# Performance work log

Hardware: AMD Instinct MI355X
Metric: run time of the kernel (lower is better)

The kernel has to match this reference:

```python
import math
import jax, jax.numpy as jnp
from jax import lax

D_MODEL = 1024
BATCH = 8
SEQ = 2048
DEPTH = 4
DEC_BATCH = 128
DEC_SEQ = 1
PAST_LEN = 16384

N_MIXERS = 3
LAYER_MIXER = tuple(i % N_MIXERS for i in range(DEPTH))
N_RET_LAYERS = LAYER_MIXER.count(0)
N_SSD_LAYERS = LAYER_MIXER.count(1)
N_HG_LAYERS = LAYER_MIXER.count(2)
EPS = 1e-6

RET_HEADS = D_MODEL // 256
RET_QK_DIM = D_MODEL // RET_HEADS
RET_V_DIM = 2 * RET_QK_DIM
RET_CHUNK = 128
ROPE_BASE = 10000.0

SSD_D_INNER = 2 * D_MODEL
SSD_HEAD_DIM = 64
SSD_HEADS = SSD_D_INNER // SSD_HEAD_DIM
SSD_GROUPS = 4
SSD_STATE = 128
SSD_CONV = 4
SSD_CONV_DIM = SSD_D_INNER + 2 * SSD_GROUPS * SSD_STATE
SSD_CHUNK = 128
DT_MIN = 0.001
DT_MAX = 0.1

HG_KEY_DIM = 128
HG_HEADS = D_MODEL // HG_KEY_DIM
HG_VAL_DIM = D_MODEL // HG_HEADS
HG_CHUNK = 64

D_FF = -(-8 * D_MODEL // (3 * 256)) * 256


def _rmsnorm(x, w=None):
    y = x * lax.rsqrt(jnp.mean(x * x, axis=-1, keepdims=True) + EPS)
    return y if w is None else y * w


def _rotary(x, pos):
    half = x.shape[-1] // 2
    inv = 1.0 / (ROPE_BASE ** (jnp.arange(half, dtype=jnp.float32) / half))
    ang = pos.astype(jnp.float32)[:, None] * inv[None, :]
    cos = jnp.cos(ang)[None, :, None, :]
    sin = jnp.sin(ang)[None, :, None, :]
    x1, x2 = x[..., :half], x[..., half:]
    return jnp.concatenate([x1 * cos - x2 * sin, x2 * cos + x1 * sin], axis=-1)


def _chunk_recurrence(q, k, v, log_a, h0, chunk):
    B, L = q.shape[0], q.shape[1]
    c = min(chunk, L)
    n = -(-L // c)
    pad = n * c - L

    def prep(t):
        t = t.astype(jnp.float32)
        if pad:
            t = jnp.pad(t, [(0, 0), (0, pad)] + [(0, 0)] * (t.ndim - 2))
        return jnp.moveaxis(t.reshape((B, n, c) + t.shape[2:]), 1, 0)

    qs, ks, vs, las = prep(q), prep(k), prep(v), prep(log_a)
    mask = jnp.tril(jnp.ones((c, c), dtype=bool))
    per_channel = log_a.ndim == 4

    def step(S, blk):
        qc, kc, vc, ac = blk
        cum = jnp.cumsum(ac, axis=1)
        tot = cum[:, -1]
        seg = cum[:, :, None] - cum[:, None]
        if per_channel:
            dec = jnp.exp(jnp.where(mask[None, :, :, None, None], seg, -jnp.inf))
            scores = jnp.einsum('bihk,bjhk,bijhk->bijh', qc, kc, dec)
            q_in = qc * jnp.exp(cum)
            k_out = kc * jnp.exp(tot[:, None] - cum)
            s_dec = jnp.exp(tot)[..., None]
        else:
            dec = jnp.exp(jnp.where(mask[None, :, :, None], seg, -jnp.inf))
            scores = jnp.einsum('bihk,bjhk->bijh', qc, kc) * dec
            q_in = qc * jnp.exp(cum)[..., None]
            k_out = kc * jnp.exp(tot[:, None] - cum)[..., None]
            s_dec = jnp.exp(tot)[..., None, None]
        o = jnp.einsum('bijh,bjhv->bihv', scores, vc) + jnp.einsum('bihk,bhkv->bihv', q_in, S)
        S = S * s_dec + jnp.einsum('bjhk,bjhv->bhkv', k_out, vc)
        return S, o

    S, o = lax.scan(step, h0.astype(jnp.float32), (qs, ks, vs, las))
    o = jnp.moveaxis(o, 0, 1).reshape((B, n * c) + o.shape[3:])[:, :L]
    return o, S


def _retention(h, pos, state, w_in, w_out):
    B, L, _ = h.shape
    qk = RET_HEADS * RET_QK_DIM
    vd = RET_HEADS * RET_V_DIM
    q, k, v, g = jnp.split(h @ w_in, [qk, 2 * qk, 2 * qk + vd], axis=-1)
    q = _rotary(q.reshape(B, L, RET_HEADS, RET_QK_DIM), pos)
    k = _rotary(k.reshape(B, L, RET_HEADS, RET_QK_DIM), pos) * (RET_QK_DIM ** -0.5)
    v = v.reshape(B, L, RET_HEADS, RET_V_DIM)
    log_gamma = jnp.log1p(-jnp.exp2(-5.0 - jnp.arange(RET_HEADS, dtype=jnp.float32)))
    log_a = jnp.broadcast_to(log_gamma, (B, L, RET_HEADS))
    o, new_state = _chunk_recurrence(q, k, v, log_a, state, RET_CHUNK)
    o = _rmsnorm(o).reshape(B, L, vd)
    return (jax.nn.silu(g) * o) @ w_out, new_state


def _ssd(h, state, conv_buf, w_in, conv_w, conv_b, dt_bias, a_log, d_skip, norm_w, w_out):
    B, L, _ = h.shape
    z, xbc, dt = jnp.split(h @ w_in, [SSD_D_INNER, SSD_D_INNER + SSD_CONV_DIM], axis=-1)
    xpad = jnp.concatenate([conv_buf.astype(jnp.float32), xbc], axis=1)
    conv = conv_b + sum(xpad[:, w:w + L] * conv_w[w] for w in range(SSD_CONV))
    new_buf = xpad[:, L:]
    xbc = jax.nn.silu(conv)
    gn = SSD_GROUPS * SSD_STATE
    xs, bm, cm = jnp.split(xbc, [SSD_D_INNER, SSD_D_INNER + gn], axis=-1)
    dt = jax.nn.softplus(dt + dt_bias)
    a = -jnp.exp(a_log.astype(jnp.float32))
    xs = xs.reshape(B, L, SSD_HEADS, SSD_HEAD_DIM)
    rep = SSD_HEADS // SSD_GROUPS
    bm = jnp.repeat(bm.reshape(B, L, SSD_GROUPS, SSD_STATE), rep, axis=2)
    cm = jnp.repeat(cm.reshape(B, L, SSD_GROUPS, SSD_STATE), rep, axis=2)
    y, new_state = _chunk_recurrence(cm, bm, xs * dt[..., None], dt * a, state, SSD_CHUNK)
    y = y + d_skip[:, None] * xs
    y = y.reshape(B, L, SSD_D_INNER) * jax.nn.silu(z)
    y = _rmsnorm(y.reshape(B, L, SSD_GROUPS, SSD_D_INNER // SSD_GROUPS)).reshape(B, L, SSD_D_INNER) * norm_w
    return y @ w_out, new_state, new_buf


def _hgrn2(h, state, lb, w_in, norm_w, w_out):
    B, L, _ = h.shape
    kd = HG_HEADS * HG_KEY_DIM
    vd = HG_HEADS * HG_VAL_DIM
    q, f, i, g = jnp.split(h @ w_in, [kd, 2 * kd, 2 * kd + vd], axis=-1)
    q = jax.nn.silu(q).reshape(B, L, HG_HEADS, HG_KEY_DIM) * (HG_KEY_DIM ** -0.5)
    f = lb + (1.0 - lb) * jax.nn.sigmoid(f)
    k = (1.0 - f).reshape(B, L, HG_HEADS, HG_KEY_DIM)
    log_a = jnp.log(f).reshape(B, L, HG_HEADS, HG_KEY_DIM)
    v = i.reshape(B, L, HG_HEADS, HG_VAL_DIM)
    o, new_state = _chunk_recurrence(q, k, v, log_a, state, HG_CHUNK)
    o = _rmsnorm(o, norm_w).reshape(B, L, vd) * jax.nn.silu(g)
    return o @ w_out, new_state


def _swiglu(h, w_in, w_out):
    gate, up = jnp.split(h @ w_in, 2, axis=-1)
    return (jax.nn.silu(gate) * up) @ w_out


def _trunk(x, c, pos0, h_ret, h_ssd, conv_buf, h_hg, p):
    B, L, _ = x.shape
    x = x.astype(jnp.float32)
    pos = pos0 + jnp.arange(L, dtype=jnp.int32)
    c_act = jax.nn.silu(c.astype(jnp.float32))
    lb = jnp.cumsum(jax.nn.softmax(p['hg_lb_logits'].astype(jnp.float32), axis=0), axis=0)
    lb = lb - lb[:1]
    new_ret, new_ssd, new_conv, new_hg = [], [], [], []
    for layer in range(DEPTH):
        mod = c_act @ p['w_ada'][layer] + p['b_ada'][layer]
        sh_m, sc_m, g_m, sh_f, sc_f, g_f = [m[:, None, :] for m in jnp.split(mod, 6, axis=-1)]
        h = _rmsnorm(x, p['norm_mix_pre'][layer]) * (1.0 + sc_m) + sh_m
        kind = LAYER_MIXER[layer]
        j = LAYER_MIXER[:layer].count(kind)
        if kind == 0:
            out, s = _retention(h, pos, h_ret[j], p['ret_w_in'][j], p['ret_w_out'][j])
            new_ret.append(s)
        elif kind == 1:
            out, s, buf = _ssd(h, h_ssd[j], conv_buf[j], p['ssd_w_in'][j], p['ssd_conv_w'][j],
                               p['ssd_conv_b'][j], p['ssd_dt_bias'][j], p['ssd_a_log'][j],
                               p['ssd_d'][j], p['ssd_norm'][j], p['ssd_w_out'][j])
            new_ssd.append(s)
            new_conv.append(buf)
        else:
            out, s = _hgrn2(h, h_hg[j], lb[layer], p['hg_w_in'][j], p['hg_norm'][j], p['hg_w_out'][j])
            new_hg.append(s)
        x = x + g_m * _rmsnorm(out, p['norm_mix_post'][layer])
        h = _rmsnorm(x, p['norm_ffn_pre'][layer]) * (1.0 + sc_f) + sh_f
        x = x + g_f * _rmsnorm(_swiglu(h, p['ffn_w_in'][layer], p['ffn_w_out'][layer]), p['norm_ffn_post'][layer])
    return x, jnp.stack(new_ret), jnp.stack(new_ssd), jnp.stack(new_conv), jnp.stack(new_hg)


def setup_inputs(seed: int = 0) -> dict:
    key = jax.random.key(seed)
    keys = iter(jax.random.split(key, 32))

    def nrm(shape, scale):
        return scale * jax.random.normal(next(keys), shape, jnp.float32)

    def gain(shape):
        return 1.0 + nrm(shape, 0.05)

    D = D_MODEL
    ret_in = 2 * RET_HEADS * RET_QK_DIM + 2 * RET_HEADS * RET_V_DIM
    ssd_in = 2 * SSD_D_INNER + 2 * SSD_GROUPS * SSD_STATE + SSD_HEADS
    hg_in = 2 * HG_HEADS * HG_KEY_DIM + 2 * HG_HEADS * HG_VAL_DIM
    dt = jnp.exp(jax.random.uniform(next(keys), (N_SSD_LAYERS, SSD_HEADS), jnp.float32,
                                    math.log(DT_MIN), math.log(DT_MAX)))
    a_log = jnp.log(jax.random.uniform(next(keys), (N_SSD_LAYERS, SSD_HEADS), jnp.float32, 1.0, 16.0))
    return {
        'x_prompt': nrm((BATCH, SEQ, D), 1.0),
        'x_sample': nrm((DEC_BATCH, DEC_SEQ, D), 1.0),
        'c_prompt': nrm((BATCH, D), 1.0),
        'c_sample': nrm((DEC_BATCH, D), 1.0),
        'state_ret': nrm((N_RET_LAYERS, DEC_BATCH, RET_HEADS, RET_QK_DIM, RET_V_DIM), 0.1),
        'state_ssd': nrm((N_SSD_LAYERS, DEC_BATCH, SSD_HEADS, SSD_STATE, SSD_HEAD_DIM), 0.1),
        'state_conv': nrm((N_SSD_LAYERS, DEC_BATCH, SSD_CONV - 1, SSD_CONV_DIM), 1.0),
        'state_hgrn': nrm((N_HG_LAYERS, DEC_BATCH, HG_HEADS, HG_KEY_DIM, HG_VAL_DIM), 0.3),
        'w_ada': nrm((DEPTH, D, 6 * D), 0.5 * D ** -0.5),
        'b_ada': nrm((DEPTH, 6 * D), 0.1),
        'norm_mix_pre': gain((DEPTH, D)),
        'norm_mix_post': gain((DEPTH, D)),
        'norm_ffn_pre': gain((DEPTH, D)),
        'norm_ffn_post': gain((DEPTH, D)),
        'ret_w_in': nrm((N_RET_LAYERS, D, ret_in), D ** -0.5),
        'ret_w_out': nrm((N_RET_LAYERS, RET_HEADS * RET_V_DIM, D), (RET_HEADS * RET_V_DIM) ** -0.5),
        'ssd_w_in': nrm((N_SSD_LAYERS, D, ssd_in), D ** -0.5),
        'ssd_conv_w': nrm((N_SSD_LAYERS, SSD_CONV, SSD_CONV_DIM), SSD_CONV ** -0.5),
        'ssd_conv_b': nrm((N_SSD_LAYERS, SSD_CONV_DIM), 0.02),
        'ssd_dt_bias': dt + jnp.log(-jnp.expm1(-dt)),
        'ssd_a_log': a_log,
        'ssd_d': gain((N_SSD_LAYERS, SSD_HEADS)),
        'ssd_norm': gain((N_SSD_LAYERS, SSD_D_INNER)),
        'ssd_w_out': nrm((N_SSD_LAYERS, SSD_D_INNER, D), SSD_D_INNER ** -0.5),
        'hg_w_in': nrm((N_HG_LAYERS, D, hg_in), D ** -0.5),
        'hg_lb_logits': nrm((DEPTH, HG_HEADS * HG_KEY_DIM), 1.0),
# ... rest of the reference not shown
```

## Files before the change

### kernel.hip

```cpp
#include <hip/hip_runtime.h>
#include <cstdio>
#include <cstdint>
namespace pg8 {
#define PG8_LAS __attribute__((address_space(3)))
typedef unsigned short bf16_t;
typedef short bf16x8 __attribute__((ext_vector_type(8)));
typedef float f32x4 __attribute__((ext_vector_type(4)));
typedef unsigned u32x4 __attribute__((ext_vector_type(4)));
constexpr int BM = 256, BK = 64, HALF = 128, HTB = HALF * BK * 2  , STAGE_BYTES = 8 * HTB, NXCD = 8, WGM = 8;

__host__ __device__ __forceinline__ int lds_byte(int r, int c) { const int st = (r >> 4) * 2 + (c >> 5), rr = r & 15, cc = c & 31, ob = rr * 64 + cc * 2; return st * 1024 + (ob ^ (((ob >> 9) & 1) << 5)); }
__host__ __device__ __forceinline__ void stage_rc(int b, int& R, int& C) { const int st = b / 1024, sb = b % 1024, swz = sb ^ (((sb >> 9) & 1) << 5); R = (st >> 1) * 16 + swz / 64; C = (st & 1) * 32 + (swz % 64) / 2; }
__host__ __device__ __forceinline__ int perm32(int rho) { const int n = rho >> 4, i = rho & 15; return 8 * (i >> 2) + 4 * n + (i & 3); }

struct Unit { int pm, pn; };
struct Gemm { const bf16_t* A; const bf16_t* Bt; int M, N, K; };

struct StaticOrder {
    int nM, nN, nwg, G, c;
    __host__ __device__ void init(int M, int N, int G_, int c_) { nM = M / BM; nN = N / BM; nwg = nM * nN; G = G_; c = c_; }
    __host__ __device__ bool next(int i, Unit& u) const {
        const long L = (long)i * G + c; if (L >= nwg) return false;
        int wgid = (int)L; { const int q = nwg / NXCD, r = nwg % NXCD, xcd = wgid % NXCD, off = wgid / NXCD; wgid = (xcd < r ? xcd * (q + 1) : r * (q + 1) + (xcd - r) * q) + off; }
        const int nig = WGM * nN, gid = wgid / nig, fm = gid * WGM, gsz = (nM - fm) < WGM ? (nM - fm) : WGM;
// ... 428 lines not shown
            const int row = F.tid >> 1, hf = F.tid & 1;
            f32x4 va0 = (f32x4){0.f, 0.f, 0.f, 0.f}, va1 = va0, vb0 = va0, vb1 = va0;
#pragma unroll
            for (int ww = 0; ww < 8; ++ww) { const LAS unsigned char* pr = red + (ww * R + row) * 128;
                va0 += *(const LAS f32x4*)(pr + ((2 * hf) ^ (row & 7)) * 16); va1 += *(const LAS f32x4*)(pr + ((2 * hf + 1) ^ (row & 7)) * 16);
                vb0 += *(const LAS f32x4*)(pr + ((4 + 2 * hf) ^ (row & 7)) * 16); vb1 += *(const LAS f32x4*)(pr + ((5 + 2 * hf) ^ (row & 7)) * 16); }
            if (rg * R + row < nrows) f.emit(rowbase + rg * R + row, ca + hf * 8, cb + hf * 8, va0, va1, vb0, vb1);
        }
    }
    }
    __syncthreads();
}
static_assert(8 * 128 * 128 <= SCR_BYTES, "skinny reduction buffer");

__device__ __forceinline__ int cond_of_row(int row) { return row < MPR ? (row >> 11) : (BP + row - MPR); }
template <int MODE>
__device__ __forceinline__ void resnorm_phase(Frame& F, const float* xp, const float* xs, float* X, const bf16* Y, bf16* H, const float* MOD,
                                              const float* wpost, int goff, const float* wpre, int shoff, int scoff) {
    const int gw = F.vcu * NWAVES + F.wave, NGW = F.G * NWAVES, lane = F.lane;
    for (int row = gw; row < MT; row += NGW) {
        const float* modr = MOD + (size_t)cond_of_row(row) * NMODALL;
        f32x4 x[4];
        if (MODE == 0) {
            const float* src = row < MPR ? xp + (size_t)row * D : xs + (size_t)(row - MPR) * D;
#pragma unroll
            for (int j = 0; j < 4; ++j) x[j] = *(const GAS f32x4*)(src + 4 * lane + 256 * j);
        } else {
            f32x4 y[4]; float ss = 0.f;
#pragma unroll
            for (int j = 0; j < 4; ++j) { x[j] = *(const GAS f32x4*)(X + (size_t)row * D + 4 * lane + 256 * j);
                const v2u yw = *(const GAS v2u*)(Y + (size_t)row * D + 4 * lane + 256 * j);
                y[j] = (f32x4){bflo(yw.x), bfhi(yw.x), bflo(yw.y), bfhi(yw.y)};
                ss += (y[j][0] * y[j][0] + y[j][1] * y[j][1]) + (y[j][2] * y[j][2] + y[j][3] * y[j][3]); }
            const float r1 = rsqrtf(wave_sum(ss) * (1.f / D) + EPS);
#pragma unroll
            for (int j = 0; j < 4; ++j) { const f32x4 g = *(const GAS f32x4*)(modr + goff + 4 * lane + 256 * j), wp = *(const GAS f32x4*)(wpost + 4 * lane + 256 * j);
                x[j] = x[j] + g * (y[j] * r1) * wp; }
        }
#pragma unroll
        for (int j = 0; j < 4; ++j) *(GAS f32x4*)(X + (size_t)row * D + 4 * lane + 256 * j) = x[j];
        if (MODE != 2) {
            float s2 = 0.f;
#pragma unroll
            for (int j = 0; j < 4; ++j) s2 += (x[j][0] * x[j][0] + x[j][1] * x[j][1]) + (x[j][2] * x[j][2] + x[j][3] * x[j][3]);
            const float r2 = rsqrtf(wave_sum(s2) * (1.f / D) + EPS);
#pragma unroll
            for (int j = 0; j < 4; ++j) { const int c = 4 * lane + 256 * j;
                const f32x4 wp = *(const GAS f32x4*)(wpre + c), sc = *(const GAS f32x4*)(modr + scoff + c), sh = *(const GAS f32x4*)(modr + shoff + c);
                const f32x4 h = (x[j] * r2) * wp * (sc + 1.f) + sh;
                *(GAS v2u*)(H + (size_t)row * D + c) = pack4v(h); }
        }
    }
}
template <int MIX>
__device__ __forceinline__ void gatenorm_phase(Frame& F, const bf16* RO, const bf16* GATE, bf16* GO, const float* nw) {
    const int gw = F.vcu * NWAVES + F.wave, NGW = F.G * NWAVES, lane = F.lane;
    constexpr int W = (MIX == 2) ? 1024 : 2048, NJ = W / 512;
    for (int row = gw; row < MT; row += NGW) {
        float u[NJ][8], r[NJ];
#pragma unroll
        for (int j = 0; j < NJ; ++j) {
            const int c = 8 * lane + 512 * j;
            float o[8], g[8];
            unpack8(*(const GAS v4u*)(RO + (size_t)row * W + c), o); unpack8(*(const GAS v4u*)(GATE + (size_t)row * W + c), g);
            float ss = 0.f;
#pragma unroll
            for (int e = 0; e < 8; ++e) {
                if (MIX == 0) { u[j][e] = o[e] * g[e]; ss += o[e] * o[e]; }
                else if (MIX == 1) { u[j][e] = o[e] * g[e]; ss += u[j][e] * u[j][e]; }
                else { u[j][e] = o[e] * g[e]; ss += o[e] * o[e]; }
            }
            if (MIX == 2) r[j] = rsqrtf(grp16_sum(ss) * (1.f / 128.f) + EPS); else r[j] = rsqrtf(wave_sum(ss) * (1.f / 512.f) + EPS);
        }
#pragma unroll
        for (int j = 0; j < NJ; ++j) {
            const int c = 8 * lane + 512 * j;
            float v[8];
#pragma unroll
            for (int e = 0; e < 8; ++e) { float wgt = 1.f; if (MIX == 1) wgt = nw[c + e]; if (MIX == 2) wgt = nw[(c + e) & 127]; v[e] = u[j][e] * r[j] * wgt; }
            *(GAS v4u*)(GO + (size_t)row * W + c) = pack8(v);
        }
    }
}

template <int OFF> __device__ __forceinline__ bf16x8 tr_frag(unsigned addr) {
    s16x4 lo, hi;
    asm volatile("ds_read_b64_tr_b16 %0, %2\n\tds_read_b64_tr_b16 %1, %2 offset:%3\n\ts_waitcnt lgkmcnt(0)" : "=&v"(lo), "=&v"(hi) : "v"(addr), "i"(OFF) : "memory");
    return __builtin_shufflevector(lo, hi, 0, 1, 2, 3, 4, 5, 6, 7);
}
template <int OFF> __device__ __forceinline__ void tr_frag2(unsigned a0, unsigned a1, bf16x8& f0, bf16x8& f1) {
    s16x4 l0, h0, l1, h1;
    asm volatile("ds_read_b64_tr_b16 %0, %4\n\tds_read_b64_tr_b16 %1, %4 offset:%6\n\tds_read_b64_tr_b16 %2, %5\n\tds_read_b64_tr_b16 %3, %5 offset:%6\n\ts_waitcnt lgkmcnt(0)"
                 : "=&v"(l0), "=&v"(h0), "=&v"(l1), "=&v"(h1) : "v"(a0), "v"(a1), "i"(OFF) : "memory");
    f0 = __builtin_shufflevector(l0, h0, 0, 1, 2, 3, 4, 5, 6, 7); f1 = __builtin_shufflevector(l1, h1, 0, 1, 2, 3, 4, 5, 6, 7);
}

template <class Cf, class OutFn>
__device__ __forceinline__ void rec_step(LAS unsigned char* lds, const int w, const int lane, f32x4 (&S)[Cf::KPW][Cf::VS / 16], const LAS float* cum, const OutFn& out, const int tok0) {
    constexpr int C = Cf::C, KD = Cf::KD, VS = Cf::VS, NIT = C / 16, NJT = C / 16, NVT = VS / 16, KSK = KD / 32, KSC = C / 32;
    constexpr int RSK = Cf::RSK, RSV = Cf::RSV, RSP = Cf::RSP;
    constexpr bool CH = Cf::CH;
    const int fr = lane & 15, fq = lane >> 4, q4 = fr >> 2, p4 = fr & 3;
    const unsigned lbase = (unsigned)(size_t)lds;
    constexpr int NP = NIT * NJT, PPW = (NP + 7) / 8;
#pragma unroll
    for (int tt = 0; tt < PPW; ++tt) { const int t = w + 8 * tt;
        if (t < NP) { const int it = t / NJT, jt = t % NJT;
            f32x4 p = (f32x4){0.f, 0.f, 0.f, 0.f};
            if (jt <= it) {
#pragma unroll
                for (int ks = 0; ks < KSK; ++ks) {
                    const bf16x8 a = *(const LAS bf16x8*)(lds + Cf::KA + (16 * jt + fr) * RSK + (32 * ks + 8 * fq) * 2);
                    const bf16x8 b = *(const LAS bf16x8*)(lds + Cf::QA + (16 * it + fr) * RSK + (32 * ks + 8 * fq) * 2);
                    p = MFMA16(a, b, p); }
                const int i = 16 * it + fr;
                if (!CH) { const float ci = cum[i];
#pragma unroll
                    for (int r = 0; r < 4; ++r) { const int j = 16 * jt + 4 * fq + r; const float e = __expf(fminf(ci - cum[j], 0.f)); p[r] = (j <= i) ? p[r] * e : 0.f; } }
                else {
#pragma unroll
                    for (int r = 0; r < 4; ++r) { const int j = 16 * jt + 4 * fq + r; p[r] = (j <= i) ? p[r] : 0.f; } }
            }
            *(LAS v2u*)(lds + Cf::PM + (16 * it + fr) * RSP + (16 * jt + 4 * fq) * 2) = pack4v(p);
        } }
    constexpr int NO = NVT * NIT, OPW = (NO + 7) / 8;
    f32x4 O[OPW];
#pragma unroll
    for (int tt = 0; tt < OPW; ++tt) { const int t = w + 8 * tt; O[tt] = (f32x4){0.f, 0.f, 0.f, 0.f};
        if (t < NO) { const int vt = t / NIT, it = t % NIT; f32x4 o = (f32x4){0.f, 0.f, 0.f, 0.f};
#pragma unroll
            for (int ks = 0; ks < KSK; ++ks) {
                const bf16x8 a = *(const LAS bf16x8*)(lds + Cf::ST + (16 * vt + fr) * RSK + (32 * ks + 8 * fq) * 2);
                const bf16x8 b = *(const LAS bf16x8*)(lds + Cf::QB + (16 * it + fr) * RSK + (32 * ks + 8 * fq) * 2);
                o = MFMA16(a, b, o); }
            if (!CH) o = o * __expf(cum[16 * it + fr]);
            O[tt] = o; } }
#pragma unroll
    for (int ki = 0; ki < Cf::KPW; ++ki) { const int kt = w + 8 * ki;
        if (!CH) { const float d = __expf(cum[C - 1]);
#pragma unroll
            for (int vt = 0; vt < NVT; ++vt) S[ki][vt] = S[ki][vt] * d; }
        else { const LAS float* ds = (const LAS float*)(lds + Cf::DS) + 16 * kt + 4 * fq; const f32x4 d = (f32x4){ds[0], ds[1], ds[2], ds[3]};
#pragma unroll
            for (int vt = 0; vt < NVT; ++vt) S[ki][vt] = S[ki][vt] * d; }
#pragma unroll
        for (int ks = 0; ks < KSC; ++ks) {
            const bf16x8 a = tr_frag<4 * RSK>(lbase + Cf::KB + (32 * ks + 8 * fq + q4) * RSK + (16 * kt + 4 * p4) * 2);
#pragma unroll
            for (int vt = 0; vt < NVT; vt += 2) { bf16x8 b0, b1;
                tr_frag2<4 * RSV>(lbase + Cf::VB + (32 * ks + 8 * fq + q4) * RSV + (16 * vt + 4 * p4) * 2, lbase + Cf::VB + (32 * ks + 8 * fq + q4) * RSV + (16 * (vt + 1) + 4 * p4) * 2, b0, b1);
                S[ki][vt] = MFMA16(a, b0, S[ki][vt]); S[ki][vt + 1] = MFMA16(a, b1, S[ki][vt + 1]); } } }
    __syncthreads();
#pragma unroll
    for (int tt = 0; tt < OPW; ++tt) { const int t = w + 8 * tt;
        if (t < NO) { const int vt = t / NIT, it = t % NIT; f32x4 o = O[tt];
#pragma unroll
            for (int ks = 0; ks < KSC; ++ks) {
                const bf16x8 a = tr_frag<4 * RSV>(lbase + Cf::V + (32 * ks + 8 * fq + q4) * RSV + (16 * vt + 4 * p4) * 2);
                const bf16x8 b = *(const LAS bf16x8*)(lds + Cf::PM + (16 * it + fr) * RSP + (32 * ks + 8 * fq) * 2);
                o = MFMA16(a, b, o); }
            out(tok0 + 16 * it + fr, 16 * it + fr, 16 * vt + 4 * fq, o); } }
#pragma unroll
    for (int ki = 0; ki < Cf::KPW; ++ki) { const int kt = w + 8 * ki;
#pragma unroll
        for (int vt = 0; vt < NVT; ++vt) *(LAS v2u*)(lds + Cf::ST + (16 * vt + fr) * RSK + (16 * kt + 4 * fq) * 2) = pack4v(S[ki][vt]); }
    __syncthreads();
}
template <class Cf> __device__ __forceinline__ void rec_zero_state(Frame& F, f32x4 (&S)[Cf::KPW][Cf::VS / 16]) {
#pragma unroll
    for (int ki = 0; ki < Cf::KPW; ++ki)
#pragma unroll
        for (int vt = 0; vt < Cf::VS / 16; ++vt) S[ki][vt] = (f32x4){0.f, 0.f, 0.f, 0.f};
    for (int o = F.tid * 16; o < Cf::VS * Cf::RSK; o += 512 * 16) *(LAS v4u*)(F.lds + Cf::ST + o) = (v4u){0u, 0u, 0u, 0u};
}
template <class Cf> __device__ __forceinline__ void rec_store_state(Frame& F, const f32x4 (&S)[Cf::KPW][Cf::VS / 16], float* dst, int ldv) {
    const int fr = F.lane & 15, fq = F.lane >> 4;
#pragma unroll
    for (int ki = 0; ki < Cf::KPW; ++ki) { const int kt = F.wave + 8 * ki;
#pragma unroll
        for (int vt = 0; vt < Cf::VS / 16; ++vt)
#pragma unroll
// ... 21 lines not shown
    vr = *(const GAS v4u*)(vg + (size_t)(tid >> 3) * 2048 + (tid & 7) * 8);
    const float vsc = __expf((float)(63 - (tid >> 3)) * lg);
    for (int c = 0; c < SEQ / 64; ++c) {
#pragma unroll
        for (int i = 0; i < 4; ++i) { const int pc = tid + 512 * i, row = pc >> 5, c16 = pc & 31;
            *(LAS v4u*)(F.lds + CfRet::QA + row * 528 + c16 * 16) = qr[i]; *(LAS v4u*)(F.lds + CfRet::KA + row * 528 + c16 * 16) = kr[i]; }
        { const int row = tid >> 3, c16 = tid & 7; *(LAS v4u*)(F.lds + CfRet::V + row * 144 + c16 * 16) = vr;
          float f[8]; unpack8(vr, f);
#pragma unroll
          for (int e = 0; e < 8; ++e) f[e] *= vsc;
          *(LAS v4u*)(F.lds + CfRet::VB + row * 144 + c16 * 16) = pack8(f); }
        if (c + 1 < SEQ / 64) { const size_t r0 = (size_t)(c + 1) * 64;
#pragma unroll
            for (int i = 0; i < 4; ++i) { const int pc = tid + 512 * i, row = pc >> 5, c16 = pc & 31; qr[i] = *(const GAS v4u*)(qg + (r0 + row) * 1024 + c16 * 8); kr[i] = *(const GAS v4u*)(kg + (r0 + row) * 1024 + c16 * 8); }
            vr = *(const GAS v4u*)(vg + (r0 + (tid >> 3)) * 2048 + (tid & 7) * 8); }
        __syncthreads();
        rec_step<CfRet>(F.lds, F.wave, F.lane, S, cum, out, c * 64);
    }
    rec_store_state<CfRet>(F, S, st_out + ((size_t)(b * 4 + h) * 256) * 512 + vs * 64, 512);
}
__device__ __forceinline__ void ret_sample_items(Frame& F, const bf16* Q, const bf16* K, const bf16* V, bf16* RO, const float* st_in, float* st_out) {
    LAS float* qk = (LAS float*)F.lds; LAS float* red = qk + 512;
    const int tid = F.tid, lane = F.lane, w = F.wave;
    for (int item = F.vcu; item < MS * 4; item += F.G) {
        const int bs = item >> 2, h = item & 3; const size_t row = MPR + bs;
        __syncthreads();
        qk[tid] = tid < 256 ? bf2f(Q[row * 1024 + h * 256 + tid]) : bf2f(K[row * 1024 + h * 256 + (tid - 256)]);
        float v[8]; unpack8(*(const GAS v4u*)(V + row * 2048 + h * 512 + 8 * lane), v);
        __syncthreads();
        const float g = 1.f - exp2f(-5.f - (float)h);
        const float* sin = st_in + ((size_t)(bs * 4 + h) * 256) * 512 + 8 * lane; float* sout = st_out + ((size_t)(bs * 4 + h) * 256) * 512 + 8 * lane;
// ... 46 lines not shown
    const bool stg_thr = tid < 480; const int r0 = tid / 40;
    v4u raw[6];
#define SSD_LOAD_RAW(cc) do { const bf16* rp_ = xg + ((long)((cc) * 64 - 3 + r0) * 3072 + gcolc); _Pragma("unroll") for (int k_ = 0; k_ < 6; ++k_) { const int row_ = r0 + 12 * k_, tk_ = (cc) * 64 - 3 + row_; \
        raw[k_] = (v4u){0u, 0u, 0u, 0u}; if (stg_thr && row_ < 67 && tk_ >= 0) raw[k_] = *(const GAS v4u*)(rp_ + (long)k_ * 12 * 3072); } } while (0)
#define SSD_CUM(cc) do { if (w == 0) { const float dtv_ = softplusf_(dtn + dtb); float v_ = dtv_ * a; \
        _Pragma("unroll") for (int o_ = 1; o_ < 64; o_ <<= 1) { const float u_ = __shfl_up(v_, o_); if (lane >= o_) v_ += u_; } cumb[((cc) & 1) * 64 + lane] = v_; dtvb[((cc) & 1) * 64 + lane] = dtv_; } } while (0)
    float dtn = 0.f;
    if (w == 0) dtn = dtg[(size_t)lane * 32];
    SSD_CUM(0);
    if (w == 0) dtn = dtg[(size_t)(64 + lane) * 32];
    SSD_LOAD_RAW(0);
    for (int c = 0; c < SEQ / 64; ++c) {
#pragma unroll
        for (int k = 0; k < 6; ++k) { const int row = r0 + 12 * k; if (stg_thr && row < 67) *(LAS v4u*)(F.lds + CfSsd::RAW + row * CfSsd::RSR + cg * 16) = raw[k]; }
        if (c + 1 < SEQ / 64) { SSD_CUM(c + 1); if (w == 0 && c + 2 < SEQ / 64) dtn = dtg[(size_t)((c + 2) * 64 + lane) * 32]; SSD_LOAD_RAW(c + 1); }
        __syncthreads();
        const LAS float* cum = cumb + (c & 1) * 64; const LAS float* dtv = dtvb + (c & 1) * 64; const float tot = cum[63];
        if (conv_thr) {
            float win[3][8];
#pragma unroll
            for (int r = 0; r < 3; ++r) unpack8(*(const LAS v4u*)(F.lds + CfSsd::RAW + (6 * tb + r) * CfSsd::RSR + cg * 16), win[r]);
#pragma unroll
            for (int k = 0; k < 6; ++k) { const int i = 6 * tb + k;
                if (i < 64) {
                    float x3[8], acc[8]; unpack8(*(const LAS v4u*)(F.lds + CfSsd::RAW + (i + 3) * CfSsd::RSR + cg * 16), x3);
#pragma unroll
                    for (int e = 0; e < 8; ++e) { acc[e] = br[e] + win[0][e] * wr[0][e] + win[1][e] * wr[1][e] + win[2][e] * wr[2][e] + x3[e] * wr[3][e]; acc[e] = siluf_(acc[e]);
                        win[0][e] = win[1][e]; win[1][e] = win[2][e]; win[2][e] = x3[e]; }
                    if (cg < 8) { const float dv = dtv[i], wj = dv * __expf(tot - cum[i]);
                        *(LAS v4u*)(F.lds + CfSsd::XS + i * 144 + cg * 16) = pack8(acc);
                        float f[8];
#pragma unroll
                        for (int e = 0; e < 8; ++e) f[e] = acc[e] * dv;
                        *(LAS v4u*)(F.lds + CfSsd::V + i * 144 + cg * 16) = pack8(f);
#pragma unroll
                        for (int e = 0; e < 8; ++e) f[e] = acc[e] * wj;
                        *(LAS v4u*)(F.lds + CfSsd::VB + i * 144 + cg * 16) = pack8(f); }
                    else if (cg < 24) *(LAS v4u*)(F.lds + CfSsd::KA + i * 272 + (cg - 8) * 16) = pack8(acc);
                    else *(LAS v4u*)(F.lds + CfSsd::QA + i * 272 + (cg - 24) * 16) = pack8(acc);
                } }
        }
        __syncthreads();
        rec_step<CfSsd>(F.lds, w, lane, S, cum, out, c * 64);
    }
#undef SSD_CUM
#undef SSD_LOAD_RAW
    rec_store_state<CfSsd>(F, S, st_out + ((size_t)(b * 32 + head) * 128) * 64, 64);
}
__device__ __forceinline__ void ssd_sample_items(Frame& F, const bf16* XBC, const float* DT, bf16* T, const float* st_in, float* st_out, const float* conv_st,
                                                 const float* conv_w, const float* conv_b, const float* dt_bias, const float* a_log, const float* d_skip) {
    const int gw = F.vcu * NWAVES + F.wave, NGW = F.G * NWAVES, lane = F.lane;
    LAS float* scr = (LAS float*)(F.lds + F.wave * 2048);
    __syncthreads();
    for (int item = gw; item < MS * 32; item += NGW) {
        const int bs = item >> 5, head = item & 31, grp = head >> 3; const size_t row = MPR + bs;
        asm volatile("" ::: "memory");
#pragma unroll
// ... 42 lines not shown
    LAS float* part = (LAS float*)(F.lds + CfHg::PART); LAS float* dsv = (LAS float*)(F.lds + CfHg::DS);
    __syncthreads();
    f32x4 S[CfHg::KPW][2];
    rec_zero_state<CfHg>(F, S);
    const size_t base = (size_t)(b * SEQ) * 1024 + h * 128;
    const HgOut out{RO + base + vs * 32};
    float la[8]; unsigned short qr[8]; v4u vr = (v4u){0u, 0u, 0u, 0u};
#pragma unroll
    for (int e = 0; e < 8; ++e) { const size_t ix = base + (size_t)(8 * tg + e) * 1024 + kk; la[e] = LA[ix]; qr[e] = HQ[ix]; }
    if (tid < 128) vr = *(const GAS v4u*)(HV + base + (size_t)(tid >> 2) * 1024 + vs * 32 + (tid & 3) * 8);
    for (int c = 0; c < SEQ / 32; ++c) {
        float lc[8]; lc[0] = la[0];
#pragma unroll
        for (int e = 1; e < 8; ++e) lc[e] = lc[e - 1] + la[e];
        part[tg * 128 + kk] = lc[7];
        __syncthreads();
        const float p0 = part[kk], p1 = part[128 + kk], p2 = part[256 + kk], p3 = part[384 + kk];
        const float off = (tg > 0 ? p0 : 0.f) + (tg > 1 ? p1 : 0.f) + (tg > 2 ? p2 : 0.f), tot = (p0 + p1) + (p2 + p3), ref = p0 + p1;
#pragma unroll
        for (int e = 0; e < 8; ++e) { const int i = 8 * tg + e; const float cm = off + lc[e], kf = 1.f - __expf(la[e]), qv = bf2f(qr[e]);
            const float ea = __expf(fminf(fmaxf(cm - ref, -80.f), 80.f)), eb = __expf(fminf(fmaxf(ref - cm, -80.f), 80.f));
            st_bf16_lds(F.lds + CfHg::QA + i * 272 + kk * 2, qv * ea); st_bf16_lds(F.lds + CfHg::KA + i * 272 + kk * 2, kf * eb);
            st_bf16_lds(F.lds + CfHg::QB + i * 272 + kk * 2, qv * __expf(cm)); st_bf16_lds(F.lds + CfHg::KB + i * 272 + kk * 2, kf * __expf(tot - cm)); }
        if (tg == 0) dsv[kk] = __expf(tot);
        if (tid < 128) *(LAS v4u*)(F.lds + CfHg::V + (tid >> 2) * 80 + (tid & 3) * 16) = vr;
        if (c + 1 < SEQ / 32) { const size_t b2 = base + (size_t)(c + 1) * 32 * 1024;
#pragma unroll
            for (int e = 0; e < 8; ++e) { const size_t ix = b2 + (size_t)(8 * tg + e) * 1024 + kk; la[e] = LA[ix]; qr[e] = HQ[ix]; }
            if (tid < 128) vr = *(const GAS v4u*)(HV + b2 + (size_t)(tid >> 2) * 1024 + vs * 32 + (tid & 3) * 8); }
        __syncthreads();
        rec_step<CfHg>(F.lds, F.wave, F.lane, S, (const LAS float*)nullptr, out, c * 32);
    }
    rec_store_state<CfHg>(F, S, st_out + ((size_t)(b * 8 + h) * 128) * 128 + vs * 32, 128);
}
__device__ __forceinline__ void hg_sample_items(Frame& F, const bf16* HQ, const float* LA, const bf16* HV, bf16* RO, const float* st_in, float* st_out) {
    const int gw = F.vcu * NWAVES + F.wave, NGW = F.G * NWAVES, lane = F.lane;
    LAS float* scr = (LAS float*)(F.lds + F.wave * 2048);
    __syncthreads();
    for (int item = gw; item < MS * 16; item += NGW) {
        const int bs = item >> 4, h = (item >> 1) & 7, vh = item & 1; const size_t rb = (size_t)(MPR + bs) * 1024 + h * 128;
        asm volatile("" ::: "memory");
#pragma unroll
        for (int r = 0; r < 2; ++r) { const int kk = lane + 64 * r; scr[kk] = __expf(LA[rb + kk]); scr[128 + kk] = bf2f(HQ[rb + kk]); }
        LDS_WAIT();
        const int v4 = (lane & 15) * 4, kq = lane >> 4;
// ... 215 lines not shown
```

Baseline: 3.786 ms.

## Restructure recurrence step tile deal, batch transposed LDS reads, block resnorm rows

```diff
diff --git a/kernel.hip b/kernel.hip
--- a/kernel.hip
+++ b/kernel.hip
@@ -466,71 +466,108 @@
 static_assert(8 * 128 * 128 <= SCR_BYTES, "skinny reduction buffer");
 
 __device__ __forceinline__ int cond_of_row(int row) { return row < MPR ? (row >> 11) : (BP + row - MPR); }
+struct RnParams { f32x4 gwp[4], a[4], sh[4]; };
+template <int MODE>
+__device__ __forceinline__ void rn_load_params(RnParams& P, const float* modr, const float* wpost, int goff, const float* wpre, int shoff, int scoff, int lane) {
+#pragma unroll
+    for (int j = 0; j < 4; ++j) { const int c = 4 * lane + 256 * j;
+        if (MODE != 0) P.gwp[j] = *(const GAS f32x4*)(modr + goff + c) * *(const GAS f32x4*)(wpost + c);
+        if (MODE != 2) { P.a[j] = *(const GAS f32x4*)(wpre + c) * (*(const GAS f32x4*)(modr + scoff + c) + 1.f); P.sh[j] = *(const GAS f32x4*)(modr + shoff + c); } }
+}
+template <int MODE>
+__device__ __forceinline__ void rn_row(const RnParams& P, f32x4 (&x)[4], const v2u (&yw)[4], float* Xrow, bf16* Hrow, int lane) {
+    if (MODE != 0) {
+        f32x4 y[4]; float ss = 0.f;
+#pragma unroll
+        for (int j = 0; j < 4; ++j) { y[j] = (f32x4){bflo(yw[j].x), bfhi(yw[j].x), bflo(yw[j].y), bfhi(yw[j].y)}; ss += (y[j][0] * y[j][0] + y[j][1] * y[j][1]) + (y[j][2] * y[j][2] + y[j][3] * y[j][3]); }
+        const float r1 = rsqrtf(wave_sum(ss) * (1.f / D) + EPS);
+#pragma unroll
+        for (int j = 0; j < 4; ++j) x[j] = x[j] + P.gwp[j] * (y[j] * r1);
+    }
+#pragma unroll
+    for (int j = 0; j < 4; ++j) *(GAS f32x4*)(Xrow + 4 * lane + 256 * j) = x[j];
+    if (MODE != 2) {
+        float s2 = 0.f;
+#pragma unroll
+        for (int j = 0; j < 4; ++j) s2 += (x[j][0] * x[j][0] + x[j][1] * x[j][1]) + (x[j][2] * x[j][2] + x[j][3] * x[j][3]);
+        const float r2 = rsqrtf(wave_sum(s2) * (1.f / D) + EPS);
+#pragma unroll
+        for (int j = 0; j < 4; ++j) *(GAS v2u*)(Hrow + 4 * lane + 256 * j) = pack4v((x[j] * r2) * P.a[j] + P.sh[j]);
+    }
+}
 template <int MODE>
 __device__ __forceinline__ void resnorm_phase(Frame& F, const float* xp, const float* xs, float* X, const bf16* Y, bf16* H, const float* MOD,
                                               const float* wpost, int goff, const float* wpre, int shoff, int scoff) {
     const int gw = F.vcu * NWAVES + F.wave, NGW = F.G * NWAVES, lane = F.lane;
-    for (int row = gw; row < MT; row += NGW) {
-        const float* modr = MOD + (size_t)cond_of_row(row) * NMODALL;
-        f32x4 x[4];
-        if (MODE == 0) {
-            const float* src = row < MPR ? xp + (size_t)row * D : xs + (size_t)(row - MPR) * D;
-#pragma unroll
-            for (int j = 0; j < 4; ++j) x[j] = *(const GAS f32x4*)(src + 4 * lane + 256 * j);
-        } else {
-            f32x4 y[4]; float ss = 0.f;
-#pragma unroll
-            for (int j = 0; j < 4; ++j) { x[j] = *(const GAS f32x4*)(X + (size_t)row * D + 4 * lane + 256 * j);
-                const v2u yw = *(const GAS v2u*)(Y + (size_t)row * D + 4 * lane + 256 * j);
-                y[j] = (f32x4){bflo(yw.x), bfhi(yw.x), bflo(yw.y), bfhi(yw.y)};
-                ss += (y[j][0] * y[j][0] + y[j][1] * y[j][1]) + (y[j][2] * y[j][2] + y[j][3] * y[j][3]); }
-            const float r1 = rsqrtf(wave_sum(ss) * (1.f / D) + EPS);
-#pragma unroll
-            for (int j = 0; j < 4; ++j) { const f32x4 g = *(const GAS f32x4*)(modr + goff + 4 * lane + 256 * j), wp = *(const GAS f32x4*)(wpost + 4 * lane + 256 * j);
-                x[j] = x[j] + g * (y[j] * r1) * wp; }
+    const int per = (MPR + NGW - 1) / NGW;
+    RnParams P;
+    for (int r0 = gw * per; r0 < MPR; r0 += NGW * per) {
+        const int r1 = (r0 + per < MPR) ? r0 + per : MPR;
+        int cond = r0 >> 11;
+        rn_load_params<MODE>(P, MOD + (size_t)cond * NMODALL, wpost, goff, wpre, shoff, scoff, lane);
+        f32x4 xn[4]; v2u yn[4];
+        const float* src = (MODE == 0) ? xp : X;
+#pragma unroll
+        for (int j = 0; j < 4; ++j) { xn[j] = *(const GAS f32x4*)(src + (size_t)r0 * D + 4 * lane + 256 * j); yn[j] = (v2u){0u, 0u}; if (MODE != 0) yn[j] = *(const GAS v2u*)(Y + (size_t)r0 * D + 4 * lane + 256 * j); }
+        for (int row = r0; row < r1; ++row) {
+            f32x4 x[4]; v2u yw[4];
+#pragma unroll
+            for (int j = 0; j < 4; ++j) { x[j] = xn[j]; yw[j] = yn[j]; }
+            if ((row >> 11) != cond) { cond = row >> 11; rn_load_params<MODE>(P, MOD + (size_t)cond * NMODALL, wpost, goff, wpre, shoff, scoff, lane); }
+            if (row + 1 < r1) {
+#pragma unroll
+                for (int j = 0; j < 4; ++j) { xn[j] = *(const GAS f32x4*)(src + (size_t)(row + 1) * D + 4 * lane + 256 * j); if (MODE != 0) yn[j] = *(const GAS v2u*)(Y + (size_t)(row + 1) * D + 4 * lane + 256 * j); } }
+            rn_row<MODE>(P, x, yw, X + (size_t)row * D, H + (size_t)row * D, lane);
         }
-#pragma unroll
-        for (int j = 0; j < 4; ++j) *(GAS f32x4*)(X + (size_t)row * D + 4 * lane + 256 * j) = x[j];
-        if (MODE != 2) {
-            float s2 = 0.f;
-#pragma unroll
-            for (int j = 0; j < 4; ++j) s2 += (x[j][0] * x[j][0] + x[j][1] * x[j][1]) + (x[j][2] * x[j][2] + x[j][3] * x[j][3]);
-            const float r2 = rsqrtf(wave_sum(s2) * (1.f / D) + EPS);
-#pragma unroll
-            for (int j = 0; j < 4; ++j) { const int c = 4 * lane + 256 * j;
-                const f32x4 wp = *(const GAS f32x4*)(wpre + c), sc = *(const GAS f32x4*)(modr + scoff + c), sh = *(const GAS f32x4*)(modr + shoff + c);
-                const f32x4 h = (x[j] * r2) * wp * (sc + 1.f) + sh;
-                *(GAS v2u*)(H + (size_t)row * D + c) = pack4v(h); }
-        }
+    }
+    for (int row = MPR + gw; row < MT; row += NGW) {
+        rn_load_params<MODE>(P, MOD + (size_t)cond_of_row(row) * NMODALL, wpost, goff, wpre, shoff, scoff, lane);
+        f32x4 x[4]; v2u yw[4];
+        const float* src = (MODE == 0) ? xs + (size_t)(row - MPR) * D : X + (size_t)row * D;
+#pragma unroll
+        for (int j = 0; j < 4; ++j) { x[j] = *(const GAS f32x4*)(src + 4 * lane + 256 * j); yw[j] = (v2u){0u, 0u}; if (MODE != 0) yw[j] = *(const GAS v2u*)(Y + (size_t)row * D + 4 * lane + 256 * j); }
+        rn_row<MODE>(P, x, yw, X + (size_t)row * D, H + (size_t)row * D, lane);
     }
 }
 template <int MIX>
 __device__ __forceinline__ void gatenorm_phase(Frame& F, const bf16* RO, const bf16* GATE, bf16* GO, const float* nw) {
     const int gw = F.vcu * NWAVES + F.wave, NGW = F.G * NWAVES, lane = F.lane;
     constexpr int W = (MIX == 2) ? 1024 : 2048, NJ = W / 512;
-    for (int row = gw; row < MT; row += NGW) {
-        float u[NJ][8], r[NJ];
-#pragma unroll
-        for (int j = 0; j < NJ; ++j) {
-            const int c = 8 * lane + 512 * j;
-            float o[8], g[8];
-            unpack8(*(const GAS v4u*)(RO + (size_t)row * W + c), o); unpack8(*(const GAS v4u*)(GATE + (size_t)row * W + c), g);
-            float ss = 0.f;
-#pragma unroll
-            for (int e = 0; e < 8; ++e) {
-                if (MIX == 0) { u[j][e] = o[e] * g[e]; ss += o[e] * o[e]; }
-                else if (MIX == 1) { u[j][e] = o[e] * g[e]; ss += u[j][e] * u[j][e]; }
-                else { u[j][e] = o[e] * g[e]; ss += o[e] * o[e]; }
+    const int per = (MPR + NGW - 1) / NGW;
+    float wv[NJ][8];
+#pragma unroll
+    for (int j = 0; j < NJ; ++j)
+#pragma unroll
+        for (int e = 0; e < 8; ++e) { const int c = 8 * lane + 512 * j + e; wv[j][e] = (MIX == 1) ? nw[c] : ((MIX == 2) ? nw[c & 127] : 1.f); }
+#pragma unroll 1
+    for (int seg = 0; seg < 2; ++seg) {
+        const int r0 = seg == 0 ? gw * per : MPR + gw;
+        const int r1 = seg == 0 ? ((r0 + per < MPR) ? r0 + per : MPR) : ((r0 < MT) ? r0 + 1 : r0);
+        if (r0 >= r1) continue;
+        v4u on[NJ], gn[NJ];
+#pragma unroll
+        for (int j = 0; j < NJ; ++j) { on[j] = *(const GAS v4u*)(RO + (size_t)r0 * W + 8 * lane + 512 * j); gn[j] = *(const GAS v4u*)(GATE + (size_t)r0 * W + 8 * lane + 512 * j); }
+        for (int row = r0; row < r1; ++row) {
+            v4u oc[NJ], gc[NJ];
+#pragma unroll
+            for (int j = 0; j < NJ; ++j) { oc[j] = on[j]; gc[j] = gn[j]; }
+            if (row + 1 < r1) {
+#pragma unroll
+                for (int j = 0; j < NJ; ++j) { on[j] = *(const GAS v4u*)(RO + (size_t)(row + 1) * W + 8 * lane + 512 * j); gn[j] = *(const GAS v4u*)(GATE + (size_t)(row + 1) * W + 8 * lane + 512 * j); } }
+            float u[NJ][8], r[NJ];
+#pragma unroll
+            for (int j = 0; j < NJ; ++j) {
+                float o[8], g[8]; unpack8(oc[j], o); unpack8(gc[j], g);
+                float ss = 0.f;
+#pragma unroll
+                for (int e = 0; e < 8; ++e) { u[j][e] = o[e] * g[e]; ss += (MIX == 1) ? u[j][e] * u[j][e] : o[e] * o[e]; }
+                if (MIX == 2) r[j] = rsqrtf(grp16_sum(ss) * (1.f / 128.f) + EPS); else r[j] = rsqrtf(wave_sum(ss) * (1.f / 512.f) + EPS);
             }
-            if (MIX == 2) r[j] = rsqrtf(grp16_sum(ss) * (1.f / 128.f) + EPS); else r[j] = rsqrtf(wave_sum(ss) * (1.f / 512.f) + EPS);
-        }
-#pragma unroll
-        for (int j = 0; j < NJ; ++j) {
-            const int c = 8 * lane + 512 * j;
-            float v[8];
-#pragma unroll
-            for (int e = 0; e < 8; ++e) { float wgt = 1.f; if (MIX == 1) wgt = nw[c + e]; if (MIX == 2) wgt = nw[(c + e) & 127]; v[e] = u[j][e] * r[j] * wgt; }
-            *(GAS v4u*)(GO + (size_t)row * W + c) = pack8(v);
+#pragma unroll
+            for (int j = 0; j < NJ; ++j) { float v[8];
+#pragma unroll
+                for (int e = 0; e < 8; ++e) v[e] = u[j][e] * r[j] * wv[j][e];
+                *(GAS v4u*)(GO + (size_t)row * W + 8 * lane + 512 * j) = pack8(v); }
         }
     }
 }
@@ -547,6 +584,10 @@
     f0 = __builtin_shufflevector(l0, h0, 0, 1, 2, 3, 4, 5, 6, 7); f1 = __builtin_shufflevector(l1, h1, 0, 1, 2, 3, 4, 5, 6, 7);
 }
 
+#define LDS_BARRIER() do { asm volatile("s_waitcnt lgkmcnt(0)" ::: "memory"); __builtin_amdgcn_s_barrier(); asm volatile("" ::: "memory"); } while (0)
+#define TRRD(dst, addr, off) asm volatile("ds_read_b64_tr_b16 %0, %1 offset:%2" : "=&v"(dst) : "v"(addr), "i"(off) : "memory")
+#define TR_WAIT() do { asm volatile("s_waitcnt lgkmcnt(0)" ::: "memory"); __builtin_amdgcn_sched_barrier(0); } while (0)
+#define TR_JOIN(lo, hi) __builtin_shufflevector(lo, hi, 0, 1, 2, 3, 4, 5, 6, 7)
 template <class Cf, class OutFn>
 __device__ __forceinline__ void rec_step(LAS unsigned char* lds, const int w, const int lane, f32x4 (&S)[Cf::KPW][Cf::VS / 16], const LAS float* cum, const OutFn& out, const int tok0) {
     constexpr int C = Cf::C, KD = Cf::KD, VS = Cf::VS, NIT = C / 16, NJT = C / 16, NVT = VS / 16, KSK = KD / 32, KSC = C / 32;
@@ -554,39 +595,62 @@
     constexpr bool CH = Cf::CH;
     const int fr = lane & 15, fq = lane >> 4, q4 = fr >> 2, p4 = fr & 3;
     const unsigned lbase = (unsigned)(size_t)lds;
-    constexpr int NP = NIT * NJT, PPW = (NP + 7) / 8;
-#pragma unroll
-    for (int tt = 0; tt < PPW; ++tt) { const int t = w + 8 * tt;
-        if (t < NP) { const int it = t / NJT, jt = t % NJT;
-            f32x4 p = (f32x4){0.f, 0.f, 0.f, 0.f};
-            if (jt <= it) {
+    constexpr int NP = NIT * NJT, PPW = (NP + 7) / 8, NO = NVT * NIT, OPW = (NO + 7) / 8;
+    static_assert((NIT == 4 && NVT == 4) || (NP <= 8 && NO <= 8), "tile deal");
+    constexpr bool SHQ = (NIT == 4) && !CH;
+    const int it = (NIT == 4) ? (w & 3) : (w / NJT);
+    f32x4 O[OPW];
+    if constexpr (SHQ) {
+        f32x4 p[2] = {(f32x4){0.f, 0.f, 0.f, 0.f}, (f32x4){0.f, 0.f, 0.f, 0.f}};
+        f32x4 o2[2] = {(f32x4){0.f, 0.f, 0.f, 0.f}, (f32x4){0.f, 0.f, 0.f, 0.f}};
+        const int j0 = w >> 2;
+#pragma unroll
+        for (int ks = 0; ks < KSK; ++ks) {
+            const bf16x8 qf = *(const LAS bf16x8*)(lds + Cf::QA + (16 * it + fr) * RSK + (32 * ks + 8 * fq) * 2);
+#pragma unroll
+            for (int tt = 0; tt < 2; ++tt) { const int jt = j0 + 2 * tt;
+                if (jt <= it) { const bf16x8 a = *(const LAS bf16x8*)(lds + Cf::KA + (16 * jt + fr) * RSK + (32 * ks + 8 * fq) * 2); p[tt] = MFMA16(a, qf, p[tt]); }
+                const bf16x8 s = *(const LAS bf16x8*)(lds + Cf::ST + (16 * jt + fr) * RSK + (32 * ks + 8 * fq) * 2); o2[tt] = MFMA16(s, qf, o2[tt]); }
+        }
+        const int i = 16 * it + fr; const float ci = cum[i], ei = __expf(ci);
+#pragma unroll
+        for (int tt = 0; tt < 2; ++tt) { const int jt = j0 + 2 * tt;
+#pragma unroll
+            for (int r = 0; r < 4; ++r) { const int j = 16 * jt + 4 * fq + r; const float e = __expf(fminf(ci - cum[j], 0.f)); p[tt][r] = (j <= i) ? p[tt][r] * e : 0.f; }
+            *(LAS v2u*)(lds + Cf::PM + (16 * it + fr) * RSP + (16 * jt + 4 * fq) * 2) = pack4v(p[tt]);
+            O[tt] = o2[tt] * ei; }
+    } else {
+#pragma unroll
+        for (int tt = 0; tt < PPW; ++tt) { const int t = w + 8 * tt;
+            if (t < NP) { const int it1 = t / NJT, jt = t % NJT;
+                f32x4 p = (f32x4){0.f, 0.f, 0.f, 0.f};
+                if (jt <= it1) {
+#pragma unroll
+                    for (int ks = 0; ks < KSK; ++ks) {
+                        const bf16x8 a = *(const LAS bf16x8*)(lds + Cf::KA + (16 * jt + fr) * RSK + (32 * ks + 8 * fq) * 2);
+                        const bf16x8 b = *(const LAS bf16x8*)(lds + Cf::QA + (16 * it1 + fr) * RSK + (32 * ks + 8 * fq) * 2);
+                        p = MFMA16(a, b, p); }
+                    const int i = 16 * it1 + fr;
+                    if (!CH) { const float ci = cum[i];
+#pragma unroll
+                        for (int r = 0; r < 4; ++r) { const int j = 16 * jt + 4 * fq + r; const float e = __expf(fminf(ci - cum[j], 0.f)); p[r] = (j <= i) ? p[r] * e : 0.f; } }
+                    else {
+#pragma unroll
+                        for (int r = 0; r < 4; ++r) { const int j = 16 * jt + 4 * fq + r; p[r] = (j <= i) ? p[r] : 0.f; } }
+                }
+                *(LAS v2u*)(lds + Cf::PM + (16 * it1 + fr) * RSP + (16 * jt + 4 * fq) * 2) = pack4v(p);
+            } }
+#pragma unroll
+        for (int tt = 0; tt < OPW; ++tt) { const int t = w + 8 * tt; O[tt] = (f32x4){0.f, 0.f, 0.f, 0.f};
+            if (t < NO) { const int vt = t / NIT, it3 = t % NIT; f32x4 o = (f32x4){0.f, 0.f, 0.f, 0.f};
 #pragma unroll
                 for (int ks = 0; ks < KSK; ++ks) {
-                    const bf16x8 a = *(const LAS bf16x8*)(lds + Cf::KA + (16 * jt + fr) * RSK + (32 * ks + 8 * fq) * 2);
-                    const bf16x8 b = *(const LAS bf16x8*)(lds + Cf::QA + (16 * it + fr) * RSK + (32 * ks + 8 * fq) * 2);
-                    p = MFMA16(a, b, p); }
-                const int i = 16 * it + fr;
-                if (!CH) { const float ci = cum[i];
-#pragma unroll
-                    for (int r = 0; r < 4; ++r) { const int j = 16 * jt + 4 * fq + r; const float e = __expf(fminf(ci - cum[j], 0.f)); p[r] = (j <= i) ? p[r] * e : 0.f; } }
-                else {
-#pragma unroll
-                    for (int r = 0; r < 4; ++r) { const int j = 16 * jt + 4 * fq + r; p[r] = (j <= i) ? p[r] : 0.f; } }
-            }
-            *(LAS v2u*)(lds + Cf::PM + (16 * it + fr) * RSP + (16 * jt + 4 * fq) * 2) = pack4v(p);
-        } }
-    constexpr int NO = NVT * NIT, OPW = (NO + 7) / 8;
-    f32x4 O[OPW];
-#pragma unroll
-    for (int tt = 0; tt < OPW; ++tt) { const int t = w + 8 * tt; O[tt] = (f32x4){0.f, 0.f, 0.f, 0.f};
-        if (t < NO) { const int vt = t / NIT, it = t % NIT; f32x4 o = (f32x4){0.f, 0.f, 0.f, 0.f};
-#pragma unroll
-            for (int ks = 0; ks < KSK; ++ks) {
-                const bf16x8 a = *(const LAS bf16x8*)(lds + Cf::ST + (16 * vt + fr) * RSK + (32 * ks + 8 * fq) * 2);
-                const bf16x8 b = *(const LAS bf16x8*)(lds + Cf::QB + (16 * it + fr) * RSK + (32 * ks + 8 * fq) * 2);
-                o = MFMA16(a, b, o); }
-            if (!CH) o = o * __expf(cum[16 * it + fr]);
-            O[tt] = o; } }
+                    const bf16x8 a = *(const LAS bf16x8*)(lds + Cf::ST + (16 * vt + fr) * RSK + (32 * ks + 8 * fq) * 2);
+                    const bf16x8 b = *(const LAS bf16x8*)(lds + Cf::QB + (16 * it3 + fr) * RSK + (32 * ks + 8 * fq) * 2);
+                    o = MFMA16(a, b, o); }
+                if (!CH) o = o * __expf(cum[16 * it3 + fr]);
+                O[tt] = o; } }
+    }
 #pragma unroll
     for (int ki = 0; ki < Cf::KPW; ++ki) { const int kt = w + 8 * ki;
         if (!CH) { const float d = __expf(cum[C - 1]);
@@ -594,29 +658,54 @@
             for (int vt = 0; vt < NVT; ++vt) S[ki][vt] = S[ki][vt] * d; }
         else { const LAS float* ds = (const LAS float*)(lds + Cf::DS) + 16 * kt + 4 * fq; const f32x4 d = (f32x4){ds[0], ds[1], ds[2], ds[3]};
 #pragma unroll
-            for (int vt = 0; vt < NVT; ++vt) S[ki][vt] = S[ki][vt] * d; }
+            for (int vt = 0; vt < NVT; ++vt) S[ki][vt] = S[ki][vt] * d; } }
+    {
+        s16x4 vl[KSC][NVT], vh[KSC][NVT], kl[KSC][Cf::KPW], kh[KSC][Cf::KPW];
 #pragma unroll
         for (int ks = 0; ks < KSC; ++ks) {
-            const bf16x8 a = tr_frag<4 * RSK>(lbase + Cf::KB + (32 * ks + 8 * fq + q4) * RSK + (16 * kt + 4 * p4) * 2);
-#pragma unroll
-            for (int vt = 0; vt < NVT; vt += 2) { bf16x8 b0, b1;
-                tr_frag2<4 * RSV>(lbase + Cf::VB + (32 * ks + 8 * fq + q4) * RSV + (16 * vt + 4 * p4) * 2, lbase + Cf::VB + (32 * ks + 8 * fq + q4) * RSV + (16 * (vt + 1) + 4 * p4) * 2, b0, b1);
-                S[ki][vt] = MFMA16(a, b0, S[ki][vt]); S[ki][vt + 1] = MFMA16(a, b1, S[ki][vt + 1]); } } }
-    __syncthreads();
-#pragma unroll
-    for (int tt = 0; tt < OPW; ++tt) { const int t = w + 8 * tt;
-        if (t < NO) { const int vt = t / NIT, it = t % NIT; f32x4 o = O[tt];
-#pragma unroll
-            for (int ks = 0; ks < KSC; ++ks) {
-                const bf16x8 a = tr_frag<4 * RSV>(lbase + Cf::V + (32 * ks + 8 * fq + q4) * RSV + (16 * vt + 4 * p4) * 2);
-                const bf16x8 b = *(const LAS bf16x8*)(lds + Cf::PM + (16 * it + fr) * RSP + (32 * ks + 8 * fq) * 2);
-                o = MFMA16(a, b, o); }
-            out(tok0 + 16 * it + fr, 16 * it + fr, 16 * vt + 4 * fq, o); } }
+#pragma unroll
+            for (int vt = 0; vt < NVT; ++vt) { const unsigned ad = lbase + Cf::VB + (32 * ks + 8 * fq + q4) * RSV + (16 * vt + 4 * p4) * 2; TRRD(vl[ks][vt], ad, 0); TRRD(vh[ks][vt], ad, 4 * RSV); }
+#pragma unroll
+            for (int ki = 0; ki < Cf::KPW; ++ki) { const unsigned ad = lbase + Cf::KB + (32 * ks + 8 * fq + q4) * RSK + (16 * (w + 8 * ki) + 4 * p4) * 2; TRRD(kl[ks][ki], ad, 0); TRRD(kh[ks][ki], ad, 4 * RSK); } }
+        TR_WAIT();
+#pragma unroll
+        for (int ks = 0; ks < KSC; ++ks)
+#pragma unroll
+            for (int ki = 0; ki < Cf::KPW; ++ki) { const bf16x8 a = TR_JOIN(kl[ks][ki], kh[ks][ki]);
+#pragma unroll
+                for (int vt = 0; vt < NVT; ++vt) S[ki][vt] = MFMA16(a, TR_JOIN(vl[ks][vt], vh[ks][vt]), S[ki][vt]); }
+    }
+    LDS_BARRIER();
+    if constexpr (NIT == 4) {
+        const int v0 = w >> 2;
+        s16x4 al[KSC][2], ah[KSC][2]; bf16x8 pb[KSC];
+#pragma unroll
+        for (int ks = 0; ks < KSC; ++ks) {
+#pragma unroll
+            for (int tt = 0; tt < 2; ++tt) { const unsigned ad = lbase + Cf::V + (32 * ks + 8 * fq + q4) * RSV + (16 * (v0 + 2 * tt) + 4 * p4) * 2; TRRD(al[ks][tt], ad, 0); TRRD(ah[ks][tt], ad, 4 * RSV); } }
+#pragma unroll
+        for (int ks = 0; ks < KSC; ++ks) pb[ks] = *(const LAS bf16x8*)(lds + Cf::PM + (16 * it + fr) * RSP + (32 * ks + 8 * fq) * 2);
+        TR_WAIT();
+#pragma unroll
+        for (int ks = 0; ks < KSC; ++ks) { O[0] = MFMA16(TR_JOIN(al[ks][0], ah[ks][0]), pb[ks], O[0]); O[1] = MFMA16(TR_JOIN(al[ks][1], ah[ks][1]), pb[ks], O[1]); }
+        out(tok0 + 16 * it + fr, 16 * it + fr, 16 * v0 + 4 * fq, O[0]);
+        out(tok0 + 16 * it + fr, 16 * it + fr, 16 * (v0 + 2) + 4 * fq, O[1]);
+    } else {
+#pragma unroll
+        for (int tt = 0; tt < OPW; ++tt) { const int t = w + 8 * tt;
+            if (t < NO) { const int vt = t / NIT, it2 = t % NIT; f32x4 o = O[tt];
+#pragma unroll
+                for (int ks = 0; ks < KSC; ++ks) {
+                    const bf16x8 a = tr_frag<4 * RSV>(lbase + Cf::V + (32 * ks + 8 * fq + q4) * RSV + (16 * vt + 4 * p4) * 2);
+                    const bf16x8 b = *(const LAS bf16x8*)(lds + Cf::PM + (16 * it2 + fr) * RSP + (32 * ks + 8 * fq) * 2);
+                    o = MFMA16(a, b, o); }
+                out(tok0 + 16 * it2 + fr, 16 * it2 + fr, 16 * vt + 4 * fq, o); } }
+    }
 #pragma unroll
     for (int ki = 0; ki < Cf::KPW; ++ki) { const int kt = w + 8 * ki;
 #pragma unroll
         for (int vt = 0; vt < NVT; ++vt) *(LAS v2u*)(lds + Cf::ST + (16 * vt + fr) * RSK + (16 * kt + 4 * fq) * 2) = pack4v(S[ki][vt]); }
-    __syncthreads();
+    LDS_BARRIER();
 }
 template <class Cf> __device__ __forceinline__ void rec_zero_state(Frame& F, f32x4 (&S)[Cf::KPW][Cf::VS / 16]) {
 #pragma unroll
@@ -668,7 +757,7 @@
 #pragma unroll
             for (int i = 0; i < 4; ++i) { const int pc = tid + 512 * i, row = pc >> 5, c16 = pc & 31; qr[i] = *(const GAS v4u*)(qg + (r0 + row) * 1024 + c16 * 8); kr[i] = *(const GAS v4u*)(kg + (r0 + row) * 1024 + c16 * 8); }
             vr = *(const GAS v4u*)(vg + (r0 + (tid >> 3)) * 2048 + (tid & 7) * 8); }
-        __syncthreads();
+        LDS_BARRIER();
         rec_step<CfRet>(F.lds, F.wave, F.lane, S, cum, out, c * 64);
     }
     rec_store_state<CfRet>(F, S, st_out + ((size_t)(b * 4 + h) * 256) * 512 + vs * 64, 512);
@@ -745,7 +834,7 @@
 #pragma unroll
         for (int k = 0; k < 6; ++k) { const int row = r0 + 12 * k; if (stg_thr && row < 67) *(LAS v4u*)(F.lds + CfSsd::RAW + row * CfSsd::RSR + cg * 16) = raw[k]; }
         if (c + 1 < SEQ / 64) { SSD_CUM(c + 1); if (w == 0 && c + 2 < SEQ / 64) dtn = dtg[(size_t)((c + 2) * 64 + lane) * 32]; SSD_LOAD_RAW(c + 1); }
-        __syncthreads();
+        LDS_BARRIER();
         const LAS float* cum = cumb + (c & 1) * 64; const LAS float* dtv = dtvb + (c & 1) * 64; const float tot = cum[63];
         if (conv_thr) {
             float win[3][8];
@@ -771,7 +860,7 @@
                     else *(LAS v4u*)(F.lds + CfSsd::QA + i * 272 + (cg - 24) * 16) = pack8(acc);
                 } }
         }
-        __syncthreads();
+        LDS_BARRIER();
         rec_step<CfSsd>(F.lds, w, lane, S, cum, out, c * 64);
     }
 #undef SSD_CUM
@@ -844,7 +933,7 @@
 #pragma unroll
         for (int e = 1; e < 8; ++e) lc[e] = lc[e - 1] + la[e];
         part[tg * 128 + kk] = lc[7];
-        __syncthreads();
+        LDS_BARRIER();
         const float p0 = part[kk], p1 = part[128 + kk], p2 = part[256 + kk], p3 = part[384 + kk];
         const float off = (tg > 0 ? p0 : 0.f) + (tg > 1 ? p1 : 0.f) + (tg > 2 ? p2 : 0.f), tot = (p0 + p1) + (p2 + p3), ref = p0 + p1;
 #pragma unroll
@@ -858,7 +947,7 @@
 #pragma unroll
             for (int e = 0; e < 8; ++e) { const size_t ix = b2 + (size_t)(8 * tg + e) * 1024 + kk; la[e] = LA[ix]; qr[e] = HQ[ix]; }
             if (tid < 128) vr = *(const GAS v4u*)(HV + b2 + (size_t)(tid >> 2) * 1024 + vs * 32 + (tid & 3) * 8); }
-        __syncthreads();
+        LDS_BARRIER();
         rec_step<CfHg>(F.lds, F.wave, F.lane, S, (const LAS float*)nullptr, out, c * 32);
     }
     rec_store_state<CfHg>(F, S, st_out + ((size_t)(b * 8 + h) * 128) * 128 + vs * 32, 128);
```

New measurement: 3.702 ms. -2.2%, faster.
